# Performance work log

Hardware: AMD Instinct MI355X
Metric: run time of the kernel (lower is better)

Reference implementation:

```python
"""Hybrid streaming-encoder residual block: one layer of a post-norm DeepNorm trunk.

Inputs:
  x  (BATCH, SEQ, D_MODEL) float32      residual-stream input
  p  (DEPTH, BATCH, SEQ, 256) float32   per-layer input embeddings
  plus all learned parameters (leading DEPTH axis = per-layer).
Output:
  (BATCH, SEQ, D_MODEL) float32

Per layer: one combined input projection whose columns are partitioned between a
gated-DeltaNet head group (4 heads x 128) and a forgetting-attention head group
(8 heads x 64); both read the same normalised stream; group outputs are
concatenated and mixed by one output projection; DeepNorm post-LayerNorm;
squared-ReLU MLP plus a sigmoid-gated per-layer embedding; DeepNorm post-LayerNorm.
"""
import math
import jax
import jax.numpy as jnp
from jax import lax

D_MODEL = 1024
BATCH = 8
SEQ = 2048
DEPTH = 1

CHUNK = 64
Q_BLOCK = 128
GDN_HEADS = D_MODEL // 256
GDN_DK = 128
GDN_DV = 128
GDN_WIDTH = GDN_HEADS * GDN_DV
FOX_HEADS = D_MODEL // 128
FOX_DH = 64
FOX_WIDTH = FOX_HEADS * FOX_DH
CONV_W = 4
D_FF = 4 * D_MODEL
D_PLE = 256
LN_EPS = 1e-5
NORM_EPS = 1e-6
ALPHA = (2.0 * DEPTH) ** 0.25
BETA_INIT = (8.0 * DEPTH) ** -0.25

GDN_QK = GDN_HEADS * GDN_DK
GDN_QKV = 2 * GDN_QK + GDN_WIDTH
OFF_Z = GDN_QKV
OFF_BETA = OFF_Z + GDN_WIDTH
OFF_A = OFF_BETA + GDN_HEADS
OFF_FOX = OFF_A + GDN_HEADS
OFF_F = OFF_FOX + 3 * FOX_WIDTH
D_IN = OFF_F + FOX_HEADS


def _layer_norm(x, g, b):
    xf = x.astype(jnp.float32)
    mu = jnp.mean(xf, -1, keepdims=True)
    var = jnp.mean(jnp.square(xf - mu), -1, keepdims=True)
    return ((xf - mu) * lax.rsqrt(var + LN_EPS) * g.astype(jnp.float32) + b.astype(jnp.float32)).astype(x.dtype)


def _rms_norm(x, g):
    xf = x.astype(jnp.float32)
    return (xf * lax.rsqrt(jnp.mean(xf * xf, -1, keepdims=True) + NORM_EPS) * g.astype(jnp.float32)).astype(x.dtype)


def _l2norm(x):
    xf = x.astype(jnp.float32)
    return xf * lax.rsqrt(jnp.sum(xf * xf, -1, keepdims=True) + NORM_EPS)


def _causal_conv(x, w):
    c = x.shape[-1]
    return lax.conv_general_dilated(x, w[:, None, :], window_strides=(1,), padding=[(CONV_W - 1, 0)],
                                    dimension_numbers=('NWC', 'WIO', 'NWC'), feature_group_count=c)


def _gated_delta_rule(q, k, v, beta, log_g):
    B, T, H, dk = q.shape
    dv = v.shape[-1]
    n = T // CHUNK
    f32 = jnp.float32

    def to_chunks(a):
        a = a.reshape((B, n, CHUNK) + a.shape[2:])
        return jnp.moveaxis(a, 3, 1)

    q = to_chunks(q.astype(f32)) * (dk ** -0.5)
    k = to_chunks(k.astype(f32))
    v = to_chunks(v.astype(f32))
    beta = to_chunks(beta)
    gam = jnp.cumsum(to_chunks(log_g), axis=-1)
    idx = jnp.arange(CHUNK)
    causal = idx[:, None] >= idx[None, :]
    strict = idx[:, None] > idx[None, :]
    decay = jnp.exp(jnp.where(causal, gam[..., :, None] - gam[..., None, :], -jnp.inf))

    kk = jnp.einsum('bhnid,bhnjd->bhnij', k, k)
    a_mat = jnp.where(strict, kk * beta[..., :, None] * decay, 0.0) + jnp.eye(CHUNK, dtype=f32)
    rhs = jnp.concatenate([v * beta[..., None], k * (beta * jnp.exp(gam))[..., None]], axis=-1)
    sol = lax.linalg.triangular_solve(a_mat, rhs, left_side=True, lower=True, unit_diagonal=True)
    u, w = sol[..., :dv], sol[..., dv:]

    qk_intra = jnp.where(causal, jnp.einsum('bhnid,bhnjd->bhnij', q, k) * decay, 0.0)
    q_dec = q * jnp.exp(gam)[..., None]
    k_dec = k * jnp.exp(gam[..., -1:] - gam)[..., None]
    g_last = jnp.exp(gam[..., -1])

    xs = tuple(jnp.moveaxis(a, 2, 0) for a in (q_dec, k_dec, u, w, qk_intra, g_last))

    def step(S, inp):
        qd, kd, u_c, w_c, a_c, gl = inp
        v_new = u_c - jnp.einsum('bhck,bhkv->bhcv', w_c, S)
        o = jnp.einsum('bhck,bhkv->bhcv', qd, S) + jnp.einsum('bhij,bhjv->bhiv', a_c, v_new)
        S = S * gl[..., None, None] + jnp.einsum('bhck,bhcv->bhkv', kd, v_new)
        return S, o

    s0 = jnp.zeros((B, H, dk, dv), f32)
    _, o = lax.scan(step, s0, xs)
    o = jnp.moveaxis(o, 0, 2)
    return jnp.moveaxis(o, 1, 3).reshape(B, T, H, dv)


def _forgetting_attention(q, k, v, log_f):
    B, T, H, d = q.shape
    nb = T // Q_BLOCK
    scale = d ** -0.5
    c_all = jnp.transpose(jnp.cumsum(log_f, axis=1), (0, 2, 1))
    qb = jnp.moveaxis(q.reshape(B, nb, Q_BLOCK, H, d), 1, 0)
    cb = jnp.moveaxis(c_all.reshape(B, H, nb, Q_BLOCK), 2, 0)
    k_pos = jnp.arange(T)

    def block(args):
        i, q_i, c_i = args
        s = jnp.einsum('bqhd,bkhd->bhqk', q_i, k).astype(jnp.float32) * scale
        s = s + c_i[..., :, None] - c_all[..., None, :]
        q_pos = i * Q_BLOCK + jnp.arange(Q_BLOCK)
        s = jnp.where(k_pos[None, :] <= q_pos[:, None], s, -jnp.inf)
        attn = jax.nn.softmax(s, axis=-1)
        return jnp.einsum('bhqk,bkhd->bqhd', attn.astype(v.dtype), v)

    out = lax.map(block, (jnp.arange(nb), qb, cb))
    return jnp.moveaxis(out, 0, 1).reshape(B, T, H, d)


def setup_inputs(seed: int = 0) -> dict:
    key = jax.random.key(seed)
    ks = jax.random.split(key, 24)
    f32 = jnp.float32

    def nrm(k, shape, s):
        return jax.random.normal(k, shape, f32) * s

    x = nrm(ks[0], (BATCH, SEQ, D_MODEL), 1.0)
    p = nrm(ks[1], (DEPTH, BATCH, SEQ, D_PLE), 1.0)
    ln_in_g = 1.0 + nrm(ks[2], (D_MODEL,), 0.02)
    ln_in_b = nrm(ks[3], (D_MODEL,), 0.02)
    w_in = nrm(ks[4], (DEPTH, D_MODEL, D_IN), D_MODEL ** -0.5)
    conv_w = nrm(ks[5], (DEPTH, CONV_W, GDN_QKV), CONV_W ** -0.5)
    a_log = jnp.log(jax.random.uniform(ks[6], (DEPTH, GDN_HEADS), f32, 1.0, 16.0))
    dt = jnp.exp(jax.random.uniform(ks[7], (DEPTH, GDN_HEADS), f32, math.log(1e-3), math.log(1e-1)))
    dt_bias = dt + jnp.log(-jnp.expm1(-dt))
    gdn_norm_g = 1.0 + nrm(ks[8], (DEPTH, GDN_DV), 0.02)
    b_f = jnp.linspace(1.0, 5.0, FOX_HEADS, dtype=f32)[None, :] + nrm(ks[9], (DEPTH, FOX_HEADS), 0.1)
    fox_norm_g = 1.0 + nrm(ks[10], (DEPTH, FOX_DH), 0.02)
    w_out = nrm(ks[11], (DEPTH, D_MODEL, D_MODEL), BETA_INIT * D_MODEL ** -0.5)
    ln1_g = 1.0 + nrm(ks[12], (DEPTH, D_MODEL), 0.02)
    ln1_b = nrm(ks[13], (DEPTH, D_MODEL), 0.02)
    w_up = nrm(ks[14], (DEPTH, D_MODEL, D_FF), D_MODEL ** -0.5)
    w_down = nrm(ks[15], (DEPTH, D_FF, D_MODEL), BETA_INIT * D_FF ** -0.5)
    w_ple = nrm(ks[16], (DEPTH, D_PLE, D_MODEL), BETA_INIT * D_PLE ** -0.5)
    w_ple_gate = nrm(ks[17], (DEPTH, D_MODEL, D_MODEL), D_MODEL ** -0.5)
    b_ple_gate = nrm(ks[18], (DEPTH, D_MODEL), 0.02)
    ln2_g = 1.0 + nrm(ks[19], (DEPTH, D_MODEL), 0.02)
    ln2_b = nrm(ks[20], (DEPTH, D_MODEL), 0.02)
    return {'x': x, 'p': p, 'ln_in_g': ln_in_g, 'ln_in_b': ln_in_b, 'w_in': w_in, 'conv_w': conv_w,
            'a_log': a_log, 'dt_bias': dt_bias, 'gdn_norm_g': gdn_norm_g, 'b_f': b_f,
            'fox_norm_g': fox_norm_g, 'w_out': w_out, 'ln1_g': ln1_g, 'ln1_b': ln1_b, 'w_up': w_up,
            'w_down': w_down, 'w_ple': w_ple, 'w_ple_gate': w_ple_gate, 'b_ple_gate': b_ple_gate,
            'ln2_g': ln2_g, 'ln2_b': ln2_b}


def reference(x, p, ln_in_g, ln_in_b, w_in, conv_w, a_log, dt_bias, gdn_norm_g, b_f, fox_norm_g,
              w_out, ln1_g, ln1_b, w_up, w_down, w_ple, w_ple_gate, b_ple_gate, ln2_g, ln2_b):
    B, T, _ = x.shape
    f32 = jnp.float32
    h = _layer_norm(x, ln_in_g, ln_in_b)
    for i in range(DEPTH):
        proj = h @ w_in[i]

        qkv = jax.nn.silu(_causal_conv(proj[..., :GDN_QKV], conv_w[i]))
        gq = _l2norm(qkv[..., :GDN_QK].reshape(B, T, GDN_HEADS, GDN_DK))
        gk = _l2norm(qkv[..., GDN_QK:2 * GDN_QK].reshape(B, T, GDN_HEADS, GDN_DK))
        gv = qkv[..., 2 * GDN_QK:].reshape(B, T, GDN_HEADS, GDN_DV)
        z = proj[..., OFF_Z:OFF_BETA].reshape(B, T, GDN_HEADS, GDN_DV)
        beta = jax.nn.sigmoid(proj[..., OFF_BETA:OFF_A].astype(f32))
        log_g = -jnp.exp(a_log[i].astype(f32)) * jax.nn.softplus(proj[..., OFF_A:OFF_FOX].astype(f32) + dt_bias[i].astype(f32))
        o_gdn = _gated_delta_rule(gq, gk, gv, beta, log_g).astype(x.dtype)
        o_gdn = (_rms_norm(o_gdn, gdn_norm_g[i]) * jax.nn.silu(z)).reshape(B, T, GDN_WIDTH)

        fqkv = proj[..., OFF_FOX:OFF_F].reshape(B, T, 3, FOX_HEADS, FOX_DH)
        log_f = jax.nn.log_sigmoid(proj[..., OFF_F:].astype(f32) + b_f[i].astype(f32))
        o_fox = _forgetting_attention(fqkv[:, :, 0], fqkv[:, :, 1], fqkv[:, :, 2], log_f)
        o_fox = _rms_norm(o_fox, fox_norm_g[i]).reshape(B, T, FOX_WIDTH)

        mix = jnp.concatenate([o_gdn, o_fox], axis=-1) @ w_out[i]
        h = _layer_norm(ALPHA * h + mix, ln1_g[i], ln1_b[i])

        ff = jnp.square(jax.nn.relu(h @ w_up[i])) @ w_down[i]
        ple = (p[i] @ w_ple[i]) * jax.nn.sigmoid(h @ w_ple_gate[i] + b_ple_gate[i])
        h = _layer_norm(ALPHA * h + ff + ple, ln2_g[i], ln2_b[i])
    return h
```

## Files before the change

kernel.hip:

```cpp
#include <hip/hip_runtime.h>
#include <hip/hip_cooperative_groups.h>
#include <cstdio>
namespace cg = cooperative_groups;

typedef unsigned short bf16_t;
typedef short bf16x8 __attribute__((ext_vector_type(8)));
typedef short s16x4 __attribute__((ext_vector_type(4)));
typedef float f32x16 __attribute__((ext_vector_type(16)));
typedef float f32x4 __attribute__((ext_vector_type(4)));
typedef unsigned u32x4 __attribute__((ext_vector_type(4)));
typedef unsigned u32x2 __attribute__((ext_vector_type(2)));
typedef float f32x2v __attribute__((ext_vector_type(2)));

#define DI __device__ __forceinline__
#define MFMA32(a, b, c) __builtin_amdgcn_mfma_f32_32x32x16_bf16((a), (b), (c), 0, 0, 0)

constexpr int M_TOK = 16384, DM = 1024, TSEQ = 2048;
constexpr int NPROJ = 3840;
constexpr size_t MBy = 1u << 20;
constexpr size_t OFF_WIN = 0, OFF_WOUT = 8 * MBy, OFF_WUP = 10 * MBy, OFF_WDOWN = 18 * MBy, OFF_WG = 26 * MBy, OFF_WPLE = 28 * MBy;
constexpr size_t OFF_STATS = 28 * MBy + 512 * 1024, OFF_GLAST = 28 * MBy + 640 * 1024, OFF_BAR = 29 * MBy + 512 * 1024, OFF_CTR = OFF_BAR + 14336, OFF_CF = 28 * MBy + 768 * 1024;
constexpr size_t OFF_XBUF = 31 * MBy, OFF_PCNT = OFF_BAR + 14848;
constexpr size_t OFF_GATES = 30 * MBy, OFF_GQKV = 32 * MBy, OFF_Z = 80 * MBy, OFF_FQK = 96 * MBy, OFF_VT = 128 * MBy, OFF_HB = 144 * MBy;
constexpr size_t OFF_U = 144 * MBy, OFF_W = 160 * MBy, OFF_QD = 176 * MBy, OFF_KDT = 192 * MBy, OFF_QK = 208 * MBy;
// ... 531 lines not shown
                    f32x4 a[4][2];
                    lds_read8s(ad_lds + (unsigned)((i0 * 32 + mb * 4) * 4), a);
#pragma unroll
                    for (int cb = 0; cb < 2; ++cb) {
                        const int m4 = mb + cb;
                        if (m4 < ib) {
#pragma unroll
                            for (int e = 0; e < 4; ++e) {
                                const float xx = x[m4 * 4 + e];
                                s0 -= a[0][cb][e] * xx; s1 -= a[1][cb][e] * xx; s2 -= a[2][cb][e] * xx; s3 -= a[3][cb][e] * xx;
                            }
                        } else if (m4 == ib) {
                            s1 -= a[1][cb][0] * s0;
                            s2 -= a[2][cb][0] * s0; s2 -= a[2][cb][1] * s1;
                            s3 -= a[3][cb][0] * s0; s3 -= a[3][cb][1] * s1; s3 -= a[3][cb][2] * s2;
                        }
                    }
                    __builtin_amdgcn_sched_barrier(0);
                }
                x[i0] = s0; x[i0 + 1] = s1; x[i0 + 2] = s2; x[i0 + 3] = s3;
            }
            bf16_t* dt = DT + (blk * 32 + c) * 40;
#pragma unroll
            for (int q4 = 0; q4 < 4; ++q4) {
                u32x4 o; o.x = pack2(x[8 * q4], x[8 * q4 + 1]); o.y = pack2(x[8 * q4 + 2], x[8 * q4 + 3]); o.z = pack2(x[8 * q4 + 4], x[8 * q4 + 5]); o.w = pack2(x[8 * q4 + 6], x[8 * q4 + 7]);
                *(u32x4*)(dt + q4 * 8) = o;
            }
            const int cg = blk * 32 + c;
            const float bc = sbeta[cg], bg = bc * segam[cg];
#pragma unroll
            for (int rr = 0; rr < 32; ++rr) {
                if (blk == 1) D1R[rr * 40 + c] = (bf16_t)f2bf(x[rr]);
                Tb[(blk * 32 + rr) * 72 + cg] = (bf16_t)f2bf(x[rr] * bc);
                Tg[(blk * 32 + rr) * 72 + cg] = (bf16_t)f2bf(x[rr] * bg);
            }
        }
    }
    __syncthreads();
    if (wave == 0) {
        f32x16 Pm, Qm;
#pragma unroll
        for (int e = 0; e < 16; ++e) { Pm[e] = 0.f; Qm[e] = 0.f; }
#pragma unroll
        for (int ks = 0; ks < 2; ++ks) {
            const bf16x8 a = *(const bf16x8*)(A10 + r * 40 + ks * 16 + h2 * 8);
            const bf16x8 bb = *(const bf16x8*)(DT + r * 40 + ks * 16 + h2 * 8);
            Pm = MFMA32(a, bb, Pm);
        }
#pragma unroll
        for (int sq = 0; sq < 2; ++sq) {
            u32x4 pw;
            pw.x = pack2(Pm[8 * sq + 0], Pm[8 * sq + 1]); pw.y = pack2(Pm[8 * sq + 2], Pm[8 * sq + 3]);
            pw.z = pack2(Pm[8 * sq + 4], Pm[8 * sq + 5]); pw.w = pack2(Pm[8 * sq + 6], Pm[8 * sq + 7]);
            const bf16_t* dp = D1R + r * 40 + 16 * sq + 4 * h2;
            const u32x2 lo = *(const u32x2*)dp, hi = *(const u32x2*)(dp + 8);
            u32x4 aw; aw.x = lo.x; aw.y = lo.y; aw.z = hi.x; aw.w = hi.y;
            Qm = MFMA32(__builtin_bit_cast(bf16x8, aw), __builtin_bit_cast(bf16x8, pw), Qm);
        }
        const float bc = sbeta[r], bg = bc * segam[r];
#pragma unroll
        for (int e = 0; e < 16; ++e) {
            const int il = crow(e, h2);
            Tb[(32 + il) * 72 + r] = (bf16_t)f2bf(-Qm[e] * bc);
            Tg[(32 + il) * 72 + r] = (bf16_t)f2bf(-Qm[e] * bg);
        }
    }
    __syncthreads();
    {
        const int nt = wave;
        f32x16 aU[2], aW[2];
#pragma unroll
        for (int e = 0; e < 16; ++e) { aU[0][e] = 0.f; aU[1][e] = 0.f; aW[0][e] = 0.f; aW[1][e] = 0.f; }
#pragma unroll
        for (int ks = 0; ks < 4; ++ks) {
            const bf16x8 bv = *(const bf16x8*)(vT + (nt * 32 + r) * 72 + ks * 16 + h2 * 8);
            const bf16x8 bk = *(const bf16x8*)(kT + (nt * 32 + r) * 72 + ks * 16 + h2 * 8);
#pragma unroll
            for (int mt = 0; mt < 2; ++mt) {
                const bf16x8 ab = *(const bf16x8*)(Tb + (mt * 32 + r) * 72 + ks * 16 + h2 * 8);
                const bf16x8 ag = *(const bf16x8*)(Tg + (mt * 32 + r) * 72 + ks * 16 + h2 * 8);
                aU[mt] = MFMA32(ab, bv, aU[mt]); aW[mt] = MFMA32(ag, bk, aW[mt]);
            }
        }
        bf16_t* u = (bf16_t*)(P.ws + OFF_U) + (size_t)ci * 8192;
        bf16_t* w = (bf16_t*)(P.ws + OFF_W) + (size_t)ci * 8192;
#pragma unroll
        for (int mt = 0; mt < 2; ++mt) {
            u32x4 o0, o1;
            o0.x = pack2(aU[mt][0], aU[mt][1]); o0.y = pack2(aU[mt][2], aU[mt][3]); o0.z = pack2(aU[mt][4], aU[mt][5]); o0.w = pack2(aU[mt][6], aU[mt][7]);
            o1.x = pack2(aU[mt][8], aU[mt][9]); o1.y = pack2(aU[mt][10], aU[mt][11]); o1.z = pack2(aU[mt][12], aU[mt][13]); o1.w = pack2(aU[mt][14], aU[mt][15]);
            bf16_t* d = u + (((nt * 2 + mt) * 64 + lane) * 16);
            *(u32x4*)d = o0; *(u32x4*)(d + 8) = o1;
            bf16_t* wb = w + (((mt * 8 + nt * 2 + (r >> 4)) * 64 + 32 * ((r >> 3) & 1)) * 8) + (r & 7);
#pragma unroll
            for (int e = 0; e < 16; ++e) wb[crow(e, h2) * 8] = (bf16_t)f2bf(aW[mt][e]);
        }
    }
    __syncthreads();
}

DI void fox_cumsum(const Params& P, int bh, unsigned char* smem, int tt) {
    const int tid = tt, lane = tid & 63, wave = tid >> 6;
    const int b = bh >> 3, hh = bh & 7;
    float* wsum = (float*)smem;
    const float* gates = (const float*)(P.ws + OFF_GATES);
    const float bf = P.in[9][hh];
    float v[8]; float run = 0.f;
#pragma unroll
    for (int e = 0; e < 8; ++e) {
        const float xx = gates[((size_t)b * TSEQ + tid * 8 + e) * 16 + 8 + hh] + bf;
        const float ls = fminf(xx, 0.f) - log1pf(__expf(-fabsf(xx)));
        run += ls; v[e] = run;
    }
    float sc = run;
#pragma unroll
    for (int o = 1; o < 64; o <<= 1) { const float t = shup(sc, o, lane); if (lane >= o) sc += t; }
    if (lane == 63) wsum[wave] = sc;
    __syncthreads();
    float off = sc - run;
    for (int w = 0; w < wave; ++w) off += wsum[w];
    float* cf = (float*)(P.ws + OFF_CF) + (size_t)bh * TSEQ + tid * 8;
#pragma unroll
    for (int e = 0; e < 8; ++e) cf[e] = v[e] + off;
    __syncthreads();
}

DI void gdn_scan(const Params& P, int item, unsigned char* smem, int tt) {
    const int tid = tt, lane = tid & 63, wave = tid >> 6, r = lane & 31, h2 = lane >> 5;
    const int bh = item >> 2, vs = item & 3, b = bh >> 2, hd = bh & 3;
    const int cb = bh * 32;
    bf16_t* SbT = (bf16_t*)smem;
    bf16_t* VnT = SbT + 32 * 136;
    const bool w01 = wave < 2;
    const int mt = wave & 1;
    const bf16_t* Ubase = (const bf16_t*)(P.ws + OFF_U);
    const bf16_t* Abase = (const bf16_t*)(P.ws + (w01 ? OFF_W : OFF_QD));
    const bf16_t* Kbase = (const bf16_t*)(P.ws + OFF_KDT);
    const bf16_t* QKbase = (const bf16_t*)(P.ws + OFF_QK);
    const float* glast = (const float*)(P.ws + OFF_GLAST);
    bf16_t* og = (bf16_t*)(P.ws + OFF_OG);
    f32x16 S;
#pragma unroll
    for (int e = 0; e < 16; ++e) S[e] = 0.f;
    for (int i = tid; i < 32 * 136 / 2; i += 256) ((unsigned*)SbT)[i] = 0u;
#define SCAN_LOAD_A(AF, ci_) do { const bf16_t* ap_ = Abase + (size_t)(ci_) * 8192 + (mt * 8 * 64 + lane) * 8; \
        _Pragma("unroll") for (int ks = 0; ks < 8; ++ks) AF[ks] = *(const bf16x8*)(ap_ + ks * 512); } while (0)
#define SCAN_LOAD_K(ci_) do { const bf16_t* kp_ = Kbase + (size_t)(ci_) * 8192 + (wave * 4 * 64 + lane) * 8; \
        _Pragma("unroll") for (int ks = 0; ks < 4; ++ks) Kf[ks] = *(const bf16x8*)(kp_ + ks * 512); } while (0)
#define SCAN_LOAD_X(ci_) do { if (w01) { const bf16_t* up_ = Ubase + (size_t)(ci_) * 8192 + ((vs * 2 + mt) * 64 + lane) * 16; \
            Xa = *(const u32x4*)up_; Xb = *(const u32x4*)(up_ + 8); } \
        else { const bf16_t* qp_ = QKbase + (size_t)(ci_) * 4096 + (mt * 4 * 64 + lane) * 8; \
            Xa = *(const u32x4*)qp_; Xb = *(const u32x4*)(qp_ + 512); Xc = *(const u32x4*)(qp_ + 1024); Xd = *(const u32x4*)(qp_ + 1536); } } while (0)
#define SCAN_STEP(AF, n_) do { \
        const int cn1 = cb + ((n_) + 1 < 32 ? (n_) + 1 : 31); const int cn2 = cb + ((n_) + 2 < 32 ? (n_) + 2 : 31); \
        const float gl = shlane(glreg, (n_)); \
        f32x16 acc1; \
        bf16x8 sf[8]; \
        _Pragma("unroll") for (int ks = 0; ks < 8; ++ks) sf[ks] = *(const bf16x8*)(SbT + r * 136 + ks * 16 + h2 * 8); \
        _Pragma("unroll") for (int e = 0; e < 16; ++e) acc1[e] = 0.f; \
        __builtin_amdgcn_sched_barrier(0); \
        _Pragma("unroll") for (int ks = 0; ks < 8; ++ks) acc1 = MFMA32(AF[ks], sf[ks], acc1); \
        __builtin_amdgcn_sched_barrier(0); \
        SCAN_LOAD_A(AF, cn2); \
        if (w01) { \
            u32x2 ov; \
            ov.x = pack2(bflo(Xa.x) - acc1[0], bfhi(Xa.x) - acc1[1]); ov.y = pack2(bflo(Xa.y) - acc1[2], bfhi(Xa.y) - acc1[3]); *(u32x2*)(VnT + r * 72 + mt * 32 + 0 + 4 * h2) = ov; \
            ov.x = pack2(bflo(Xa.z) - acc1[4], bfhi(Xa.z) - acc1[5]); ov.y = pack2(bflo(Xa.w) - acc1[6], bfhi(Xa.w) - acc1[7]); *(u32x2*)(VnT + r * 72 + mt * 32 + 8 + 4 * h2) = ov; \
            ov.x = pack2(bflo(Xb.x) - acc1[8], bfhi(Xb.x) - acc1[9]); ov.y = pack2(bflo(Xb.y) - acc1[10], bfhi(Xb.y) - acc1[11]); *(u32x2*)(VnT + r * 72 + mt * 32 + 16 + 4 * h2) = ov; \
            ov.x = pack2(bflo(Xb.z) - acc1[12], bfhi(Xb.z) - acc1[13]); ov.y = pack2(bflo(Xb.w) - acc1[14], bfhi(Xb.w) - acc1[15]); *(u32x2*)(VnT + r * 72 + mt * 32 + 24 + 4 * h2) = ov; \
        } \
        __syncthreads(); \
        bf16x8 Vf[4]; \
        _Pragma("unroll") for (int ks = 0; ks < 4; ++ks) Vf[ks] = *(const bf16x8*)(VnT + r * 72 + ks * 16 + h2 * 8); \
        _Pragma("unroll") for (int e = 0; e < 16; ++e) S[e] *= gl; \
        __builtin_amdgcn_sched_barrier(0); \
        _Pragma("unroll") for (int ks = 0; ks < 4; ++ks) S = MFMA32(Kf[ks], Vf[ks], S); \
        if (!w01) { \
            acc1 = MFMA32(__builtin_bit_cast(bf16x8, Xa), Vf[0], acc1); acc1 = MFMA32(__builtin_bit_cast(bf16x8, Xb), Vf[1], acc1); \
            acc1 = MFMA32(__builtin_bit_cast(bf16x8, Xc), Vf[2], acc1); acc1 = MFMA32(__builtin_bit_cast(bf16x8, Xd), Vf[3], acc1); \
        } \
        __builtin_amdgcn_sched_barrier(0); \
        SCAN_LOAD_K(cn1); \
        SCAN_LOAD_X(cn1); \
        _Pragma("unroll") for (int g = 0; g < 4; ++g) { u32x2 ov; ov.x = pack2(S[4 * g + 0], S[4 * g + 1]); ov.y = pack2(S[4 * g + 2], S[4 * g + 3]); \
            *(u32x2*)(SbT + r * 136 + wave * 32 + 8 * g + 4 * h2) = ov; } \
        if (!w01) { \
            bf16_t* op = og + ((size_t)b * TSEQ + (n_) * 64 + mt * 32) * 512 + hd * 128 + vs * 32 + r; \
            _Pragma("unroll") for (int e = 0; e < 16; ++e) op[(size_t)crow(e, h2) * 512] = (bf16_t)f2bf(acc1[e]); \
        } \
        __syncthreads(); \
    } while (0)
    const float glreg = glast[cb + (lane & 31)];
    bf16x8 Af0[8], Af1[8], Kf[4];
    u32x4 Xa, Xb, Xc, Xd;
    Xc = Xd = (u32x4){0u, 0u, 0u, 0u};
    SCAN_LOAD_A(Af0, cb); SCAN_LOAD_K(cb); SCAN_LOAD_X(cb);
    SCAN_LOAD_A(Af1, cb + 1);
    __syncthreads();
#pragma unroll 1
    for (int n = 0; n < 32; n += 2) {
        SCAN_STEP(Af0, n);
        SCAN_STEP(Af1, n + 1);
    }
#undef SCAN_LOAD_A
#undef SCAN_LOAD_K
#undef SCAN_LOAD_X
#undef SCAN_STEP
}

DI void fox_attn(const Params& P, int bh, int qb, unsigned char* smem, int tt) {
    const int tid = tt, lane = tid & 63, wave = tid >> 6, r = lane & 31, h2 = lane >> 5;
    const int b = bh >> 3, hh = bh & 7;
    constexpr int BUFB = 2 * 64 * 72 * 2 + 256;
    constexpr float L2E = 1.4426950408889634f;
    const bf16_t* fqk = (const bf16_t*)(P.ws + OFF_FQK);
    const bf16_t* vT = (const bf16_t*)(P.ws + OFF_VT) + (size_t)bh * 64 * TSEQ;
    const float* cf = (const float*)(P.ws + OFF_CF) + (size_t)bh * TSEQ;
    const int q = qb * 128 + wave * 32 + r;
    bf16x8 Qf[4];
    {
        const bf16_t* qp = fqk + ((size_t)b * TSEQ + q) * 1024 + hh * 64 + h2 * 8;
#pragma unroll
        for (int ks = 0; ks < 4; ++ks) Qf[ks] = *(const bf16x8*)(qp + ks * 16);
    }
    const float cq = cf[q] * L2E;
    float m = -1e30f, l = 0.f;
    f32x16 O[2];
#pragma unroll
    for (int e = 0; e < 16; ++e) { O[0][e] = 0.f; O[1][e] = 0.f; }
    const int ntiles = 2 * qb + 2;
    const int srow = tid >> 3, scol = (tid & 7) * 8;
    const bf16_t* kg = fqk + ((size_t)b * TSEQ + srow) * 1024 + 512 + hh * 64 + scol;
    const bf16_t* vg = vT + (size_t)srow * TSEQ + scol;
    u32x4 rk0, rk1, rv0, rv1; float rc = 0.f;
    rk0 = *(const u32x4*)kg; rk1 = *(const u32x4*)(kg + 32 * 1024);
    rv0 = *(const u32x4*)vg; rv1 = *(const u32x4*)(vg + 32 * TSEQ);
    if (tid < 64) rc = cf[tid] * L2E;
    {
        bf16_t* Ks = (bf16_t*)smem; bf16_t* VTs = Ks + 64 * 72; float* cks = (float*)(smem + 2 * 64 * 72 * 2);
        *(u32x4*)(Ks + srow * 72 + scol) = rk0; *(u32x4*)(Ks + (srow + 32) * 72 + scol) = rk1;
        *(u32x4*)(VTs + srow * 72 + scol) = rv0; *(u32x4*)(VTs + (srow + 32) * 72 + scol) = rv1;
        if (tid < 64) cks[tid] = rc;
    }
    __syncthreads();
#pragma unroll 1
    for (int kt = 0; kt < ntiles; ++kt) {
        const unsigned char* bufc = smem + (kt & 1) * BUFB;
        const bf16_t* Ks = (const bf16_t*)bufc; const bf16_t* VTs = Ks + 64 * 72; const float* cks = (const float*)(bufc + 2 * 64 * 72 * 2);
        const bool more = kt + 1 < ntiles;
        if (more) {
            const bf16_t* kg2 = kg + (size_t)(kt + 1) * 64 * 1024; const bf16_t* vg2 = vg + (kt + 1) * 64;
            rk0 = *(const u32x4*)kg2; rk1 = *(const u32x4*)(kg2 + 32 * 1024);
            rv0 = *(const u32x4*)vg2; rv1 = *(const u32x4*)(vg2 + 32 * TSEQ);
            if (tid < 64) rc = cf[(kt + 1) * 64 + tid] * L2E;
        }
        f32x16 sacc[2];
        f32x4 ckv[2][4];
        {
            bf16x8 kf[2][4];
#pragma unroll
            for (int mt = 0; mt < 2; ++mt)
#pragma unroll
                for (int ks = 0; ks < 4; ++ks) kf[mt][ks] = *(const bf16x8*)(Ks + (mt * 32 + r) * 72 + ks * 16 + h2 * 8);
#pragma unroll
            for (int mt = 0; mt < 2; ++mt)
#pragma unroll
                for (int g = 0; g < 4; ++g) ckv[mt][g] = *(const f32x4*)(cks + mt * 32 + 8 * g + 4 * h2);
#pragma unroll
            for (int e = 0; e < 16; ++e) { sacc[0][e] = 0.f; sacc[1][e] = 0.f; }
            __builtin_amdgcn_sched_barrier(0);
#pragma unroll
            for (int ks = 0; ks < 4; ++ks) { sacc[0] = MFMA32(kf[0][ks], Qf[ks], sacc[0]); sacc[1] = MFMA32(kf[1][ks], Qf[ks], sacc[1]); }
        }
        const bool diag = kt >= ntiles - 2;
        float mx = -1e30f;
        {
            const f32x2v csc = {0.125f * L2E, 0.125f * L2E};
#pragma unroll
            for (int mt = 0; mt < 2; ++mt)
#pragma unroll
                for (int g = 0; g < 4; ++g) {
                    const f32x4 ck4 = ckv[mt][g];
                    const f32x2v c01 = {ck4[0], ck4[1]}, c23 = {ck4[2], ck4[3]};
                    const f32x2v a01 = {sacc[mt][4 * g], sacc[mt][4 * g + 1]}, a23 = {sacc[mt][4 * g + 2], sacc[mt][4 * g + 3]};
                    const f32x2v s01 = a01 * csc - c01, s23 = a23 * csc - c23;
                    sacc[mt][4 * g] = s01.x; sacc[mt][4 * g + 1] = s01.y; sacc[mt][4 * g + 2] = s23.x; sacc[mt][4 * g + 3] = s23.y;
                    mx = fmaxf(fmaxf(mx, s01.x), s01.y); mx = fmaxf(fmaxf(mx, s23.x), s23.y);
                }
        }
        if (diag) {
            mx = -1e30f;
            const int qrel = q - kt * 64 - 4 * h2;
#pragma unroll
            for (int mt = 0; mt < 2; ++mt)
#pragma unroll
                for (int e = 0; e < 16; ++e) {
                    const int krel = mt * 32 + (e & 3) + 8 * (e >> 2);
                    const float sv = (krel > qrel) ? -1e30f : sacc[mt][e];
                    sacc[mt][e] = sv;
                    mx = fmaxf(mx, sv);
                }
        }
        mx = fmaxf(mx, shx(mx, 32, lane));
        const float mn = fmaxf(m, mx + cq);
        const float alpha = __builtin_amdgcn_exp2f(m - mn);
        m = mn;
        {
            const float sh = cq - mn;
            const f32x2v sh2 = {sh, sh}, al2 = {alpha, alpha};
            f32x2v rs2 = {0.f, 0.f};
#pragma unroll
            for (int mt = 0; mt < 2; ++mt)
#pragma unroll
                for (int p2 = 0; p2 < 8; ++p2) {
                    const f32x2v sv = {sacc[mt][2 * p2], sacc[mt][2 * p2 + 1]};
                    const f32x2v t = sv + sh2;
                    f32x2v pp; pp.x = __builtin_amdgcn_exp2f(t.x); pp.y = __builtin_amdgcn_exp2f(t.y);
                    sacc[mt][2 * p2] = pp.x; sacc[mt][2 * p2 + 1] = pp.y;
                    rs2 = rs2 + pp;
                }
            float rs = rs2.x + rs2.y;
            rs += shx(rs, 32, lane);
            l = l * alpha + rs;
#pragma unroll
            for (int dt = 0; dt < 2; ++dt)
#pragma unroll
                for (int p2 = 0; p2 < 8; ++p2) {
                    f32x2v ov = {O[dt][2 * p2], O[dt][2 * p2 + 1]};
                    ov = ov * al2;
                    O[dt][2 * p2] = ov.x; O[dt][2 * p2 + 1] = ov.y;
                }
        }
        {
            u32x4 vw[2][2][2];
#pragma unroll
            for (int mt = 0; mt < 2; ++mt)
#pragma unroll
                for (int s = 0; s < 2; ++s)
#pragma unroll
                    for (int dt = 0; dt < 2; ++dt) {
                        const bf16_t* vp = VTs + (dt * 32 + r) * 72 + mt * 32 + 16 * s + 4 * h2;
                        const u32x2 lo = *(const u32x2*)vp, hi = *(const u32x2*)(vp + 8);
                        vw[mt][s][dt].x = lo.x; vw[mt][s][dt].y = lo.y; vw[mt][s][dt].z = hi.x; vw[mt][s][dt].w = hi.y;
                    }
            u32x4 pw[2][2];
#pragma unroll
            for (int mt = 0; mt < 2; ++mt)
#pragma unroll
                for (int s = 0; s < 2; ++s) {
                    pw[mt][s].x = pack2(sacc[mt][8 * s + 0], sacc[mt][8 * s + 1]); pw[mt][s].y = pack2(sacc[mt][8 * s + 2], sacc[mt][8 * s + 3]);
                    pw[mt][s].z = pack2(sacc[mt][8 * s + 4], sacc[mt][8 * s + 5]); pw[mt][s].w = pack2(sacc[mt][8 * s + 6], sacc[mt][8 * s + 7]);
                }
            __builtin_amdgcn_sched_barrier(0);
#pragma unroll
            for (int mt = 0; mt < 2; ++mt)
#pragma unroll
                for (int s = 0; s < 2; ++s) {
                    const bf16x8 pf = __builtin_bit_cast(bf16x8, pw[mt][s]);
                    O[0] = MFMA32(__builtin_bit_cast(bf16x8, vw[mt][s][0]), pf, O[0]);
                    O[1] = MFMA32(__builtin_bit_cast(bf16x8, vw[mt][s][1]), pf, O[1]);
                }
        }
        if (more) {
            unsigned char* bufn = smem + ((kt + 1) & 1) * BUFB;
            bf16_t* Kn = (bf16_t*)bufn; bf16_t* VTn = Kn + 64 * 72; float* ckn = (float*)(bufn + 2 * 64 * 72 * 2);
            *(u32x4*)(Kn + srow * 72 + scol) = rk0; *(u32x4*)(Kn + (srow + 32) * 72 + scol) = rk1;
            *(u32x4*)(VTn + srow * 72 + scol) = rv0; *(u32x4*)(VTn + (srow + 32) * 72 + scol) = rv1;
            if (tid < 64) ckn[tid] = rc;
        }
        __syncthreads();
    }
    const float inv = 1.f / l;
    float ss = 0.f;
#pragma unroll
    for (int e = 0; e < 16; ++e) { O[0][e] *= inv; O[1][e] *= inv; ss += O[0][e] * O[0][e] + O[1][e] * O[1][e]; }
    ss += shx(ss, 32, lane);
    const float sc = rsqrtf(ss * (1.f / 64.f) + 1e-6f);
    bf16_t* op = (bf16_t*)(P.ws + OFF_MIX) + ((size_t)b * TSEQ + q) * 1024 + 512 + hh * 64;
    const float* fg = P.in[10];
    f32x4 ggv[2][4];
#pragma unroll
    for (int dt = 0; dt < 2; ++dt)
#pragma unroll
        for (int g = 0; g < 4; ++g) ggv[dt][g] = *(const f32x4*)(fg + dt * 32 + 8 * g + 4 * h2);
#pragma unroll
    for (int dt = 0; dt < 2; ++dt)
#pragma unroll
        for (int g = 0; g < 4; ++g) {
            const int d0 = dt * 32 + 8 * g + 4 * h2;
            const f32x4 gg = ggv[dt][g];
            u32x2 o;
            o.x = pack2(O[dt][4 * g + 0] * sc * gg[0], O[dt][4 * g + 1] * sc * gg[1]); o.y = pack2(O[dt][4 * g + 2] * sc * gg[2], O[dt][4 * g + 3] * sc * gg[3]);
            *(u32x2*)(op + d0) = o;
        }
}

#define XB_TMO      128
#define XB_XCNT(j)  (256  + 64 * (j))
#define XB_XSUB(j)  (1280 + 64 * (j))
#define XB_XGEN(j)  (2304 + 64 * (j))
#define XB_TOP      3328
#define XB_TOPGEN   3392
#define XCD_BAR_WORDS 3456
#define XB_SPIN_CAP (1u << 18)
#define LAS __attribute__((address_space(3)))
DI unsigned xb_ld(unsigned* p)              { return __hip_atomic_load(p, __ATOMIC_RELAXED, __HIP_MEMORY_SCOPE_AGENT); }
DI unsigned xb_add(unsigned* p, unsigned v) { return __hip_atomic_fetch_add(p, v, __ATOMIC_RELAXED, __HIP_MEMORY_SCOPE_AGENT); }
DI unsigned xb_xcc_id() { return (unsigned)__builtin_amdgcn_s_getreg((3 << 11) | 20) & 0xFu; }
#define XB_SPIN(cond, bar) do { unsigned _sp = 0; while (cond) { __builtin_amdgcn_s_sleep(1); \
    if ((++_sp & 255u) == 0u) { if (xb_ld(&(bar)[XB_TMO])) break; if (_sp > XB_SPIN_CAP) { atomicAdd(&(bar)[XB_TMO], 1u); break; } } } } while (0)
struct XcdBarrier { unsigned* bar; unsigned x; volatile LAS unsigned* st; };
DI XcdBarrier xcd_barrier_post(unsigned* bar, volatile LAS unsigned* st, int tid0) {
    XcdBarrier b; b.bar = bar; b.x = xb_xcc_id(); b.st = st;
    if (tid0 == 0) (void)xb_add(&bar[XB_XCNT(b.x)], 1u);
    return b;
}
DI void xcd_barrier_complete(unsigned* bar, unsigned x, unsigned& nloc, unsigned& nx) {
    const unsigned G = gridDim.x * gridDim.y * gridDim.z;
    unsigned sum, cnt, mine, sp = 0u;
    for (;;) {
        sum = 0u; cnt = 0u; mine = 0u;
#pragma unroll
        for (unsigned j = 0; j < 16; ++j) { const unsigned c = xb_ld(&bar[XB_XCNT(j)]); sum += c; cnt += (c > 0u) ? 1u : 0u; mine = (j == x) ? c : mine; }
        if (sum == G) break;
        __builtin_amdgcn_s_sleep(1);
        if ((++sp & 255u) == 0u) { if (xb_ld(&bar[XB_TMO])) break; if (sp > XB_SPIN_CAP) { atomicAdd(&bar[XB_TMO], 1u); break; } }
    }
    nloc = mine > 0u ? mine : 1u; nx = cnt > 0u ? cnt : 1u;
}
DI void xcd_barrier(const XcdBarrier& b, const int wid_s) {
    asm volatile("s_waitcnt vmcnt(0)" ::: "memory");
    __syncthreads();
    if (fresh_tid(wid_s) == 0) {
        unsigned* bar = b.bar;
        __builtin_amdgcn_s_waitcnt(0);
        unsigned nloc = b.st[0], nx = b.st[1];
        if (nloc == 0u) { xcd_barrier_complete(bar, b.x, nloc, nx); b.st[0] = nloc; b.st[1] = nx; }
        const unsigned old = xb_add(&bar[XB_XSUB(b.x)], 1u);
        const unsigned gen = old / nloc;
        if (old + 1u == (gen + 1u) * nloc) {
            __builtin_amdgcn_fence(__ATOMIC_RELEASE, "agent");
            asm volatile("s_waitcnt vmcnt(0)" ::: "memory");
            const unsigned og = xb_add(&bar[XB_TOP], 1u);
            const unsigned tg = og / nx;
            if (og + 1u == (tg + 1u) * nx) xb_add(&bar[XB_TOPGEN], 1u);
            else XB_SPIN(xb_ld(&bar[XB_TOPGEN]) == tg, bar);
            __builtin_amdgcn_fence(__ATOMIC_ACQUIRE, "agent");
            xb_add(&bar[XB_XGEN(b.x)], 1u);
            asm volatile("s_waitcnt vmcnt(0)" ::: "memory");
        } else {
            XB_SPIN(xb_ld(&bar[XB_XGEN(b.x)]) == gen, bar);
            __builtin_amdgcn_fence(__ATOMIC_ACQUIRE, "agent");
            asm volatile("s_waitcnt vmcnt(0)" ::: "memory");
        }
    }
    __syncthreads();
}


template <int MODE> struct EpiLnFused {
    static constexpr bool PERM = true, AFTER_DRAIN = true;
    const float* x; const float* g_in; const float* b_in; const float* stats;
    const float* h1; const bf16_t* pg;
    float* xbuf; unsigned* cnt; const float* g; const float* b; float* outf; bf16_t* outb;
    DI void operator()(const pg8::f32x4 (&)[2][2][4][2], const pg8::Unit&, int, int, int, int) const {}
    DI void fused(pg8::f32x4 (&acc)[2][2][4][2], const pg8::Unit& u, int wr, int wc, int fr, int fq, pg8::PG8_LAS_T ldsp, int wid, int lane) const {
        float* P = (float*)(unsigned char*)ldsp;
        float* ST = P + 2048;
        const int tid = wid * 64 + lane;
        f32x4 gi[2][2], bi[2][2];
#pragma unroll
        for (int bj = 0; bj < 2; ++bj) {
            const int col = u.pn * 256 + bj * 128 + wc * 32 + 8 * fq;
            if (MODE == 0) { gi[bj][0] = *(const f32x4*)(g_in + col); gi[bj][1] = *(const f32x4*)(g_in + col + 4); bi[bj][0] = *(const f32x4*)(b_in + col); bi[bj][1] = *(const f32x4*)(b_in + col + 4); }
        }
        f32x2v stv[2] = {{0.f, 0.f}, {0.f, 0.f}};
        f32x4 ld[2][2][2];
        u32x4 lp[2][2];
        auto issue = [&](int idx, int bufi) {
            const int row = u.pm * 256 + (idx >> 2) * 128 + wr * 64 + (idx & 3) * 16 + fr;
            if (MODE == 0) stv[bufi] = *(const f32x2v*)(stats + row * 2);
#pragma unroll
            for (int bj = 0; bj < 2; ++bj) {
                const unsigned ix = (unsigned)(row * DM + u.pn * 256 + bj * 128 + wc * 32 + 8 * fq);
                const float* src = (MODE == 0) ? x : h1;
                ld[bufi][bj][0] = *(const f32x4*)(src + ix); ld[bufi][bj][1] = *(const f32x4*)(src + ix + 4);
                if (MODE == 1) lp[bufi][bj] = *(const u32x4*)(pg + ix);
            }
        };
        issue(0, 0);
#pragma unroll
        for (int idx = 0; idx < 8; ++idx) {
            const int ai = idx >> 2, m = idx & 3, cb_ = idx & 1;
            const int rt = ai * 128 + wr * 64 + m * 16 + fr;
            if (idx + 1 < 8) issue(idx + 1, cb_ ^ 1);
            __builtin_amdgcn_sched_barrier(0);
            float sm = 0.f, sq = 0.f;
            const float mu = stv[cb_].x, rs = stv[cb_].y;
#pragma unroll
            for (int bj = 0; bj < 2; ++bj) {
                f32x4 v0, v1;
                if (MODE == 0) {
                    v0 = ((ld[cb_][bj][0] - mu) * rs * gi[bj][0] + bi[bj][0]) * ALPHA + acc[ai][bj][m][0];
                    v1 = ((ld[cb_][bj][1] - mu) * rs * gi[bj][1] + bi[bj][1]) * ALPHA + acc[ai][bj][m][1];
                } else {
                    const u32x4 w = lp[cb_][bj];
                    v0 = ld[cb_][bj][0] * ALPHA + acc[ai][bj][m][0];
                    v1 = ld[cb_][bj][1] * ALPHA + acc[ai][bj][m][1];
                    v0[0] += bflo(w.x); v0[1] += bfhi(w.x); v0[2] += bflo(w.y); v0[3] += bfhi(w.y);
                    v1[0] += bflo(w.z); v1[1] += bfhi(w.z); v1[2] += bflo(w.w); v1[3] += bfhi(w.w);
                }
                acc[ai][bj][m][0] = v0; acc[ai][bj][m][1] = v1;
#pragma unroll
                for (int e = 0; e < 4; ++e) { sm += v0[e] + v1[e]; sq += v0[e] * v0[e] + v1[e] * v1[e]; }
            }
            sm += shx(sm, 16, lane); sm += shx(sm, 32, lane);
            sq += shx(sq, 16, lane); sq += shx(sq, 32, lane);
            P[(rt * 4 + wc) * 2] = sm; P[(rt * 4 + wc) * 2 + 1] = sq;
        }
        __syncthreads();
        if (tid < 256) {
            const f32x4 a = *(const f32x4*)(P + tid * 8), c = *(const f32x4*)(P + tid * 8 + 4);
            float* slot = xbuf + ((size_t)(u.pm * 256 + tid) * 4 + u.pn) * 2;
            __hip_atomic_store(slot, (a[0] + a[2]) + (c[0] + c[2]), __ATOMIC_RELAXED, __HIP_MEMORY_SCOPE_AGENT);
            __hip_atomic_store(slot + 1, (a[1] + a[3]) + (c[1] + c[3]), __ATOMIC_RELAXED, __HIP_MEMORY_SCOPE_AGENT);
        }
        asm volatile("s_waitcnt vmcnt(0)" ::: "memory");
        __syncthreads();
        if (tid == 0) {
            xb_add(cnt + u.pm, 1u);
            unsigned sp = 0;
            while (xb_ld(cnt + u.pm) < 4u) { __builtin_amdgcn_s_sleep(1); if (++sp > (1u << 22)) break; }
        }
        __syncthreads();
        if (tid < 256) {
            float* slot = xbuf + (size_t)(u.pm * 256 + tid) * 8;
            float pv[8];
#pragma unroll
            for (int e = 0; e < 8; ++e) pv[e] = __hip_atomic_load(slot + e, __ATOMIC_RELAXED, __HIP_MEMORY_SCOPE_AGENT);
            const float sm = (pv[0] + pv[2]) + (pv[4] + pv[6]), sq = (pv[1] + pv[3]) + (pv[5] + pv[7]);
            const float mean = sm * (1.f / 1024.f);
            const float var = fmaxf(sq * (1.f / 1024.f) - mean * mean, 0.f);
            ST[tid * 2] = mean; ST[tid * 2 + 1] = rsqrtf(var + 1e-5f);
        }
        __syncthreads();
        f32x4 go[2][2], bo[2][2];
#pragma unroll
        for (int bj = 0; bj < 2; ++bj) {
            const int col = u.pn * 256 + bj * 128 + wc * 32 + 8 * fq;
            go[bj][0] = *(const f32x4*)(g + col); go[bj][1] = *(const f32x4*)(g + col + 4); bo[bj][0] = *(const f32x4*)(b + col); bo[bj][1] = *(const f32x4*)(b + col + 4);
        }
#pragma unroll
        for (int ai = 0; ai < 2; ++ai)
#pragma unroll
            for (int m = 0; m < 4; ++m) {
                const int rt = ai * 128 + wr * 64 + m * 16 + fr, row = u.pm * 256 + rt;
                const float mean = ST[rt * 2], rstd = ST[rt * 2 + 1];
#pragma unroll
                for (int bj = 0; bj < 2; ++bj) {
                    const int col = u.pn * 256 + bj * 128 + wc * 32 + 8 * fq;
                    const unsigned idx = (unsigned)(row * DM + col);
                    const f32x4 o0 = (acc[ai][bj][m][0] - mean) * rstd * go[bj][0] + bo[bj][0], o1 = (acc[ai][bj][m][1] - mean) * rstd * go[bj][1] + bo[bj][1];
                    if (outf) { *(f32x4*)(outf + idx) = o0; *(f32x4*)(outf + idx + 4) = o1; }
                    if (outb) *(u32x4*)(outb + idx) = pack8(o0, o1);
                }
            }
    }
};

template <class Epi> DI void run_gemm(pg8::PG8_LAS_T lds, const bf16_t* A, const bf16_t* Bt, int N, int K, const Epi& E, const int wid_s) {
    pg8::Gemm g{A, Bt, M_TOK, N, K}; pg8::StaticOrder S; S.init(M_TOK, N, (int)gridDim.x, (int)blockIdx.x);
    pg8::gemm_phase<Epi, pg8::StaticOrder, true, true>(lds, g, S, E, wid_s);
}
__global__ void __launch_bounds__(512, 2) fwd_mega(Params P) {
    cg::grid_group grid = cg::this_grid();
    extern __shared__ __attribute__((aligned(16))) unsigned char lds[];
    pg8::PG8_LAS_T glds = (pg8::PG8_LAS_T)lds;
    volatile LAS unsigned* xb_words = (volatile LAS unsigned*)(glds + LDS_MISC);
    volatile int* s_item = (volatile int*)(lds + LDS_MISC + 16);
    const int nblk = gridDim.x, bid = blockIdx.x;
    unsigned char* ws = P.ws;

    const int wid_s = __builtin_amdgcn_readfirstlane((int)threadIdx.x >> 6);
    if (threadIdx.x < 4) xb_words[threadIdx.x] = 0u;
    __syncthreads();
    const XcdBarrier xbar = xcd_barrier_post((unsigned*)(ws + OFF_BAR), xb_words, (int)threadIdx.x);
    if (P.out == nullptr) grid.sync();

    {
    for (int base = bid * 2; base < 3584 + 4096; base += nblk * 2) {
        PHASE_IDS
        const int it = base + team;
        if (it < 3584) {
            const float* W; int K, N, mode = 0, loc, nnt; bf16_t* Wt;
            if (it < 960) { W = P.in[4]; K = 1024; N = 3600; mode = 1; Wt = (bf16_t*)(ws + OFF_WIN); loc = it; nnt = 60; }
            else if (it < 1216) { W = P.in[11]; K = 1024; N = 1024; Wt = (bf16_t*)(ws + OFF_WOUT); loc = it - 960; nnt = 16; }
            else if (it < 2240) { W = P.in[14]; K = 1024; N = 4096; Wt = (bf16_t*)(ws + OFF_WUP); loc = it - 1216; nnt = 64; }
            else if (it < 3264) { W = P.in[15]; K = 4096; N = 1024; Wt = (bf16_t*)(ws + OFF_WDOWN); loc = it - 2240; nnt = 16; }
            else if (it < 3520) { W = P.in[17]; K = 1024; N = 1024; Wt = (bf16_t*)(ws + OFF_WG); loc = it - 3264; nnt = 16; }
            else { W = P.in[16]; K = 256; N = 1024; Wt = (bf16_t*)(ws + OFF_WPLE); loc = it - 3520; nnt = 16; }
            transpose_tile(W, K, N, Wt, loc / nnt, loc % nnt, mode, (float*)smem, tt);
        } else {
            const int row = (it - 3584) * 4 + tw;
            ln_row(P.in[0] + (size_t)row * DM, P.in[2], P.in[3], nullptr, (bf16_t*)(ws + OFF_HB) + (size_t)row * DM, (float*)(ws + OFF_STATS) + row * 2, lane);
            { const f32x4 pv = *(const f32x4*)(P.in[1] + (size_t)row * 256 + lane * 4); u32x2 w; w.x = pack2(pv[0], pv[1]); w.y = pack2(pv[2], pv[3]);
              *(u32x2*)((bf16_t*)(ws + OFF_PB) + (size_t)row * 256 + lane * 4) = w; }
        }
    }
    }
    xcd_barrier(xbar, wid_s);

    { EpiProj E{ws}; run_gemm(glds, (const bf16_t*)(ws + OFF_HB), (const bf16_t*)(ws + OFF_WIN), NPROJ, DM, E, wid_s); }
    xcd_barrier(xbar, wid_s);

    for (int rep = 0; rep < NREP(2); ++rep)
    {
    for (int base = bid * 2; base < 1024 + 64; base += nblk * 2) {
        PHASE_IDS
        const int it = base + team;
        if (it < 1024) prep_chunk(P, it, smem, tt); else fox_cumsum(P, it - 1024, smem, tt);
    }
    }
    xcd_barrier(xbar, wid_s);

    for (int rep = 0; rep < NREP(3); ++rep)
    {
    for (;;) {
        PHASE_IDS
        __syncthreads();
        if (tid == 0) *s_item = atomicAdd((int*)(ws + OFF_CTR) + rep, 1);
        __syncthreads();
        const int pr = *s_item;
        if (pr >= 64 + 512) break;
        if (pr < 64) gdn_scan(P, pr * 2 + team, smem, tt);
        else { const int fj = pr - 64; fox_attn(P, (fj & 31) * 2 + team, 15 - (fj >> 5), smem, tt); }
    }
    }
    xcd_barrier(xbar, wid_s);

    { PHASE_IDS
    for (int it = bid; it < M_TOK / 8; it += nblk) {
        const int row = it * 8 + wave8;
        bf16_t* mix = (bf16_t*)(ws + OFF_MIX) + (size_t)row * DM;
        {
            const int col = lane * 8;
            const u32x4 ov = *(const u32x4*)((const bf16_t*)(ws + OFF_OG) + (size_t)row * 512 + col);
            const u32x4 zv = *(const u32x4*)((const bf16_t*)(ws + OFF_Z) + (size_t)row * 512 + col);
            float o[8] = {bflo(ov.x), bfhi(ov.x), bflo(ov.y), bfhi(ov.y), bflo(ov.z), bfhi(ov.z), bflo(ov.w), bfhi(ov.w)};
            float z[8] = {bflo(zv.x), bfhi(zv.x), bflo(zv.y), bfhi(zv.y), bflo(zv.z), bfhi(zv.z), bflo(zv.w), bfhi(zv.w)};
            float ss = 0.f;
#pragma unroll
            for (int e = 0; e < 8; ++e) ss += o[e] * o[e];
            ss += shx(ss, 1, lane); ss += shx(ss, 2, lane); ss += shx(ss, 4, lane); ss += shx(ss, 8, lane);
            const float sc = rsqrtf(ss * (1.f / 128.f) + 1e-6f);
            const float* gg = P.in[8] + (col & 127);
            float v[8];
#pragma unroll
            for (int e = 0; e < 8; ++e) v[e] = o[e] * sc * gg[e] * siluf(z[e]);
            u32x4 w; w.x = pack2(v[0], v[1]); w.y = pack2(v[2], v[3]); w.z = pack2(v[4], v[5]); w.w = pack2(v[6], v[7]);
            *(u32x4*)(mix + col) = w;
        }
    }
    }
    xcd_barrier(xbar, wid_s);

    { EpiLnFused<0> E{P.in[0], P.in[2], P.in[3], (const float*)(ws + OFF_STATS), nullptr, nullptr, (float*)(ws + OFF_XBUF), (unsigned*)(ws + OFF_PCNT), P.in[12], P.in[13], P.out, (bf16_t*)(ws + OFF_H1B)};
      run_gemm(glds, (const bf16_t*)(ws + OFF_MIX), (const bf16_t*)(ws + OFF_WOUT), DM, DM, E, wid_s); }
    xcd_barrier(xbar, wid_s);

    { EpiUp E{(bf16_t*)(ws + OFF_FFB)}; run_gemm(glds, (const bf16_t*)(ws + OFF_H1B), (const bf16_t*)(ws + OFF_WUP), 4096, DM, E, wid_s); }
    { EpiGate E{(bf16_t*)(ws + OFF_PG), P.in[18]}; run_gemm(glds, (const bf16_t*)(ws + OFF_H1B), (const bf16_t*)(ws + OFF_WG), DM, DM, E, wid_s); }
    { EpiPle E{(bf16_t*)(ws + OFF_PG)}; run_gemm(glds, (const bf16_t*)(ws + OFF_PB), (const bf16_t*)(ws + OFF_WPLE), DM, 256, E, wid_s); }
    xcd_barrier(xbar, wid_s);

    { EpiLnFused<1> E{nullptr, nullptr, nullptr, nullptr, P.out, (const bf16_t*)(ws + OFF_PG), (float*)(ws + OFF_XBUF) + (size_t)M_TOK * 8, (unsigned*)(ws + OFF_PCNT) + 64, P.in[19], P.in[20], P.out, nullptr};
      run_gemm(glds, (const bf16_t*)(ws + OFF_FFB), (const bf16_t*)(ws + OFF_WDOWN), DM, 4096, E, wid_s); }
}

extern "C" void kernel_launch(void* const* d_in, const int* in_sizes, int n_in, void* d_out, int out_size, void* d_ws, size_t ws_size, hipStream_t stream) {
    static int grid_blocks = 0;
    if (!grid_blocks) {
        int dev = 0, cus = 0, per_cu = 0;
        (void)hipGetDevice(&dev);
        (void)hipDeviceGetAttribute(&cus, hipDeviceAttributeMultiprocessorCount, dev);
        if (hipFuncSetAttribute((const void*)fwd_mega, hipFuncAttributeMaxDynamicSharedMemorySize, LDS_BYTES) != hipSuccess) fprintf(stderr, "kernel_launch: hipFuncSetAttribute failed\n");
        (void)hipOccupancyMaxActiveBlocksPerMultiprocessor(&per_cu, (const void*)fwd_mega, 512, LDS_BYTES);
        if (per_cu < 1) fprintf(stderr, "kernel_launch: occupancy query reports %d blocks per CU\n", per_cu);
        (void)hipGetLastError();
        grid_blocks = cus;
        if (ws_size < 232 * MBy) fprintf(stderr, "kernel_launch: workspace too small (%zu)\n", ws_size);
    }
    Params p{};
    for (int i = 0; i < 21; ++i) p.in[i] = (const float*)d_in[i];
    p.out = (float*)d_out; p.ws = (unsigned char*)d_ws;
    (void)hipMemsetAsync((unsigned char*)d_ws + OFF_BAR, 0, 16384, stream);
    void* args[] = {&p};
    hipError_t e = hipLaunchCooperativeKernel((void*)fwd_mega, dim3(grid_blocks), dim3(512), args, LDS_BYTES, stream);
    if (e != hipSuccess) fprintf(stderr, "cooperative launch failed: %s (grid %d)\n", hipGetErrorString(e), grid_blocks);
}
```

Baseline: 737.8 us.

## Lazy softmax rescaling in forgetting attention and simplify LayerNorm epilogue loads

In the forgetting-attention inner loop, the running max and the O/l rescale are updated only when some lane's new max exceeds the old one by more than a threshold (ballot). The per-tile cross-lane row-sum shuffle is deferred to a single reduction after the loop. Separately, the fused LayerNorm GEMM epilogue drops its manually double-buffered prefetch of residual and stat loads in favour of a simple direct-load loop, writes partial sums only from fq==0 lanes, and switches index math to size_t. The lazy rescale removes exp/multiply work per tile but lets exponents grow up to 2^8 before renormalising. Removing the prefetch may expose load latency in the epilogue.

```diff
diff --git a/kernel.hip b/kernel.hip
--- a/kernel.hip
+++ b/kernel.hip
@@ -857,12 +857,24 @@
                 }
         }
         mx = fmaxf(mx, shx(mx, 32, lane));
-        const float mn = fmaxf(m, mx + cq);
-        const float alpha = __builtin_amdgcn_exp2f(m - mn);
-        m = mn;
+        if (__builtin_amdgcn_ballot_w64(mx + cq - m > 8.f) != 0ull) {
+            const float mn = fmaxf(m, mx + cq);
+            const float alpha = __builtin_amdgcn_exp2f(m - mn);
+            m = mn;
+            l *= alpha;
+            const f32x2v al2 = {alpha, alpha};
+#pragma unroll
+            for (int dt = 0; dt < 2; ++dt)
+#pragma unroll
+                for (int p2 = 0; p2 < 8; ++p2) {
+                    f32x2v ov = {O[dt][2 * p2], O[dt][2 * p2 + 1]};
+                    ov = ov * al2;
+                    O[dt][2 * p2] = ov.x; O[dt][2 * p2 + 1] = ov.y;
+                }
+        }
         {
-            const float sh = cq - mn;
-            const f32x2v sh2 = {sh, sh}, al2 = {alpha, alpha};
+            const float sh = cq - m;
+            const f32x2v sh2 = {sh, sh};
             f32x2v rs2 = {0.f, 0.f};
 #pragma unroll
             for (int mt = 0; mt < 2; ++mt)
@@ -874,17 +886,7 @@
                     sacc[mt][2 * p2] = pp.x; sacc[mt][2 * p2 + 1] = pp.y;
                     rs2 = rs2 + pp;
                 }
-            float rs = rs2.x + rs2.y;
-            rs += shx(rs, 32, lane);
-            l = l * alpha + rs;
-#pragma unroll
-            for (int dt = 0; dt < 2; ++dt)
-#pragma unroll
-                for (int p2 = 0; p2 < 8; ++p2) {
-                    f32x2v ov = {O[dt][2 * p2], O[dt][2 * p2 + 1]};
-                    ov = ov * al2;
-                    O[dt][2 * p2] = ov.x; O[dt][2 * p2 + 1] = ov.y;
-                }
+            l += rs2.x + rs2.y;
         }
         {
             u32x4 vw[2][2][2];
@@ -925,6 +927,7 @@
         }
         __syncthreads();
     }
+    l += shx(l, 32, lane);
     const float inv = 1.f / l;
     float ss = 0.f;
 #pragma unroll
@@ -1029,50 +1032,38 @@
             const int col = u.pn * 256 + bj * 128 + wc * 32 + 8 * fq;
             if (MODE == 0) { gi[bj][0] = *(const f32x4*)(g_in + col); gi[bj][1] = *(const f32x4*)(g_in + col + 4); bi[bj][0] = *(const f32x4*)(b_in + col); bi[bj][1] = *(const f32x4*)(b_in + col + 4); }
         }
-        f32x2v stv[2] = {{0.f, 0.f}, {0.f, 0.f}};
-        f32x4 ld[2][2][2];
-        u32x4 lp[2][2];
-        auto issue = [&](int idx, int bufi) {
-            const int row = u.pm * 256 + (idx >> 2) * 128 + wr * 64 + (idx & 3) * 16 + fr;
-            if (MODE == 0) stv[bufi] = *(const f32x2v*)(stats + row * 2);
-#pragma unroll
-            for (int bj = 0; bj < 2; ++bj) {
-                const unsigned ix = (unsigned)(row * DM + u.pn * 256 + bj * 128 + wc * 32 + 8 * fq);
-                const float* src = (MODE == 0) ? x : h1;
-                ld[bufi][bj][0] = *(const f32x4*)(src + ix); ld[bufi][bj][1] = *(const f32x4*)(src + ix + 4);
-                if (MODE == 1) lp[bufi][bj] = *(const u32x4*)(pg + ix);
+#pragma unroll
+        for (int ai = 0; ai < 2; ++ai)
+#pragma unroll
+            for (int m = 0; m < 4; ++m) {
+                const int rt = ai * 128 + wr * 64 + m * 16 + fr, row = u.pm * 256 + rt;
+                float sm = 0.f, sq = 0.f;
+                float mu = 0.f, rs = 0.f;
+                if (MODE == 0) { mu = stats[row * 2]; rs = stats[row * 2 + 1]; }
+#pragma unroll
+                for (int bj = 0; bj < 2; ++bj) {
+                    const int col = u.pn * 256 + bj * 128 + wc * 32 + 8 * fq;
+                    const size_t idx = (size_t)row * DM + col;
+                    f32x4 v0, v1;
+                    if (MODE == 0) {
+                        const f32x4 x0 = *(const f32x4*)(x + idx), x1 = *(const f32x4*)(x + idx + 4);
+                        v0 = ((x0 - mu) * rs * gi[bj][0] + bi[bj][0]) * ALPHA + acc[ai][bj][m][0];
+                        v1 = ((x1 - mu) * rs * gi[bj][1] + bi[bj][1]) * ALPHA + acc[ai][bj][m][1];
+                    } else {
+                        const u32x4 w = *(const u32x4*)(pg + idx);
+                        v0 = *(const f32x4*)(h1 + idx) * ALPHA + acc[ai][bj][m][0];
+                        v1 = *(const f32x4*)(h1 + idx + 4) * ALPHA + acc[ai][bj][m][1];
+                        v0[0] += bflo(w.x); v0[1] += bfhi(w.x); v0[2] += bflo(w.y); v0[3] += bfhi(w.y);
+                        v1[0] += bflo(w.z); v1[1] += bfhi(w.z); v1[2] += bflo(w.w); v1[3] += bfhi(w.w);
+                    }
+                    acc[ai][bj][m][0] = v0; acc[ai][bj][m][1] = v1;
+#pragma unroll
+                    for (int e = 0; e < 4; ++e) { sm += v0[e] + v1[e]; sq += v0[e] * v0[e] + v1[e] * v1[e]; }
+                }
+                sm += shx(sm, 16, lane); sm += shx(sm, 32, lane);
+                sq += shx(sq, 16, lane); sq += shx(sq, 32, lane);
+                if (fq == 0) { P[(rt * 4 + wc) * 2] = sm; P[(rt * 4 + wc) * 2 + 1] = sq; }
             }
-        };
-        issue(0, 0);
-#pragma unroll
-        for (int idx = 0; idx < 8; ++idx) {
-            const int ai = idx >> 2, m = idx & 3, cb_ = idx & 1;
-            const int rt = ai * 128 + wr * 64 + m * 16 + fr;
-            if (idx + 1 < 8) issue(idx + 1, cb_ ^ 1);
-            __builtin_amdgcn_sched_barrier(0);
-            float sm = 0.f, sq = 0.f;
-            const float mu = stv[cb_].x, rs = stv[cb_].y;
-#pragma unroll
-            for (int bj = 0; bj < 2; ++bj) {
-                f32x4 v0, v1;
-                if (MODE == 0) {
-                    v0 = ((ld[cb_][bj][0] - mu) * rs * gi[bj][0] + bi[bj][0]) * ALPHA + acc[ai][bj][m][0];
-                    v1 = ((ld[cb_][bj][1] - mu) * rs * gi[bj][1] + bi[bj][1]) * ALPHA + acc[ai][bj][m][1];
-                } else {
-                    const u32x4 w = lp[cb_][bj];
-                    v0 = ld[cb_][bj][0] * ALPHA + acc[ai][bj][m][0];
-                    v1 = ld[cb_][bj][1] * ALPHA + acc[ai][bj][m][1];
-                    v0[0] += bflo(w.x); v0[1] += bfhi(w.x); v0[2] += bflo(w.y); v0[3] += bfhi(w.y);
-                    v1[0] += bflo(w.z); v1[1] += bfhi(w.z); v1[2] += bflo(w.w); v1[3] += bfhi(w.w);
-                }
-                acc[ai][bj][m][0] = v0; acc[ai][bj][m][1] = v1;
-#pragma unroll
-                for (int e = 0; e < 4; ++e) { sm += v0[e] + v1[e]; sq += v0[e] * v0[e] + v1[e] * v1[e]; }
-            }
-            sm += shx(sm, 16, lane); sm += shx(sm, 32, lane);
-            sq += shx(sq, 16, lane); sq += shx(sq, 32, lane);
-            P[(rt * 4 + wc) * 2] = sm; P[(rt * 4 + wc) * 2 + 1] = sq;
-        }
         __syncthreads();
         if (tid < 256) {
             const f32x4 a = *(const f32x4*)(P + tid * 8), c = *(const f32x4*)(P + tid * 8 + 4);
@@ -1114,7 +1105,7 @@
 #pragma unroll
                 for (int bj = 0; bj < 2; ++bj) {
                     const int col = u.pn * 256 + bj * 128 + wc * 32 + 8 * fq;
-                    const unsigned idx = (unsigned)(row * DM + col);
+                    const size_t idx = (size_t)row * DM + col;
                     const f32x4 o0 = (acc[ai][bj][m][0] - mean) * rstd * go[bj][0] + bo[bj][0], o1 = (acc[ai][bj][m][1] - mean) * rstd * go[bj][1] + bo[bj][1];
                     if (outf) { *(f32x4*)(outf + idx) = o0; *(f32x4*)(outf + idx + 4) = o1; }
                     if (outb) *(u32x4*)(outb + idx) = pack8(o0, o1);
```

New measurement: 736.6 us. Within noise of the previous version (-0.2%).
